# Performance work log

Hardware: AMD Instinct MI355X
Metric: run time of the kernel (lower is better)

## Reference

```python
import jax, jax.numpy as jnp
from jax import lax

D_MODEL = 1024
BATCH = 2
SEQ = 8192
DEPTH = 2
DEC_BATCH = 32
DEC_SEQ = 32

A_HEADS = 8
A_HEAD_DIM = 64
DA = A_HEADS * A_HEAD_DIM
W_LORA = 64
A_LORA = 64
V_LORA = 32
G_LORA = 160
RWKV_COLS = 3 * DA + W_LORA + A_LORA + G_LORA
B_HEADS = 4
B_KEY_DIM = 128
B_VAL_DIM = 128
BK = B_HEADS * B_KEY_DIM
DB = B_HEADS * B_VAL_DIM
HGRN_COLS = 2 * BK + 2 * DB
GATE_COLS = 2 * D_MODEL
P_TOTAL = RWKV_COLS + HGRN_COLS + GATE_COLS
D_FF = 4 * D_MODEL
HGRN_BLOCK = 16
RMS_EPS = 1e-6
GN_EPS = 64e-5


def rmsnorm(x, w):
    xf = x.astype(jnp.float32)
    y = xf * lax.rsqrt(jnp.mean(xf * xf, axis=-1, keepdims=True) + RMS_EPS)
    return (y * w.astype(jnp.float32)).astype(x.dtype)


def rwkv7_recurrence(r, w, k, v, a, b, s0):
    f32 = jnp.float32
    xs = tuple(jnp.moveaxis(t.astype(f32), 1, 0) for t in (r, w, k, v, a, b))

    def step(s, inp):
        r_t, w_t, k_t, v_t, a_t, b_t = inp
        sa = jnp.einsum('bhvk,bhk->bhv', s, a_t)
        s = s * w_t[:, :, None, :] + sa[..., None] * b_t[:, :, None, :] + v_t[..., None] * k_t[:, :, None, :]
        return s, jnp.einsum('bhvk,bhk->bhv', s, r_t)

    s, ys = lax.scan(step, s0.astype(f32), xs)
    return jnp.moveaxis(ys, 0, 1), s


def hgrn2_chunked(q, k, v, logf, s0):
    f32 = jnp.float32
    bsz, t_len, n_h, _ = q.shape
    v_dim = v.shape[-1]
    pad = (-t_len) % HGRN_BLOCK

    def prep(t):
        t = jnp.pad(t.astype(f32), ((0, 0), (0, pad), (0, 0), (0, 0)))
        t = t.reshape(bsz, -1, HGRN_BLOCK, n_h, t.shape[-1])
        return jnp.transpose(t, (1, 0, 3, 2, 4))

    mask = jnp.tril(jnp.ones((HGRN_BLOCK, HGRN_BLOCK), dtype=bool))[:, :, None]

    def step(s, inp):
        qc, kc, vc, gc = inp
        g_cum = jnp.cumsum(gc, axis=2)
        diff = g_cum[:, :, :, None, :] - g_cum[:, :, None, :, :]
        decay = jnp.exp(jnp.where(mask, diff, -jnp.inf))
        att = jnp.einsum('bhtk,bhtsk,bhsk->bhts', qc, decay, kc)
        o = jnp.einsum('bhtk,bhkv->bhtv', qc * jnp.exp(g_cum), s) + jnp.einsum('bhts,bhsv->bhtv', att, vc)
        g_last = g_cum[:, :, -1:, :]
        s = jnp.exp(g_last[:, :, 0, :])[..., None] * s + jnp.einsum('bhsk,bhsv->bhkv', kc * jnp.exp(g_last - g_cum), vc)
        return s, o

    s, o = lax.scan(step, s0.astype(f32), (prep(q), prep(k), prep(v), prep(logf)))
    o = jnp.transpose(o, (1, 0, 3, 2, 4)).reshape(bsz, -1, n_h, v_dim)[:, :t_len]
    return o, s


def token_mixer(h, l, lb, shift_prev, s_rwkv, s_hgrn, v_first, p):
    f32 = jnp.float32
    bsz, t_len, _ = h.shape
    proj = h @ p['w_in'][l]
    rw = proj[..., :RWKV_COLS]
    hg = proj[..., RWKV_COLS:RWKV_COLS + HGRN_COLS]
    gates = jax.nn.sigmoid(proj[..., RWKV_COLS + HGRN_COLS:])

    prev = jnp.concatenate([shift_prev[:, None, :].astype(rw.dtype), rw[:, :-1]], axis=1)
    rw_mix = rw + (prev - rw) * p['rwkv_mu'][l]
    r, k, v, wl, al, gl = jnp.split(rw_mix, [DA, 2 * DA, 3 * DA, 3 * DA + W_LORA, 3 * DA + W_LORA + A_LORA], axis=-1)
    w_raw = (p['rwkv_w0'][l] + jnp.tanh(wl) @ p['rwkv_w2'][l]).astype(f32)
    decay = jnp.exp(-jnp.exp(-jax.nn.softplus(-w_raw) - 0.5))
    a = jax.nn.sigmoid((p['rwkv_a0'][l] + al @ p['rwkv_a2'][l]).astype(f32))
    g = jax.nn.sigmoid(gl) @ p['rwkv_g2'][l]
    if l == 0:
        v_first = v
    else:
        vg = jax.nn.sigmoid(p['rwkv_v0'][l - 1] + (v @ p['rwkv_vres_w1'][l - 1]) @ p['rwkv_vres_w2'][l - 1])
        v = v + (v_first - v) * vg

    def heads(t):
        return t.reshape(bsz, t_len, A_HEADS, A_HEAD_DIM).astype(f32)

    r_h, v_h, a_h, w_h = heads(r), heads(v), heads(a), heads(decay)
    kk = heads(k * p['rwkv_k_k'][l])
    kk = kk * lax.rsqrt(jnp.maximum(jnp.sum(kk * kk, axis=-1, keepdims=True), 1e-24))
    k_a = p['rwkv_k_a'][l].astype(f32).reshape(A_HEADS, A_HEAD_DIM)
    k_h = heads(k) * (1.0 + (a_h - 1.0) * k_a)
    y, s_rwkv_new = rwkv7_recurrence(r_h, w_h, k_h, v_h, -kk, kk * a_h, s_rwkv)
    g_mean = jnp.mean(y, axis=-1, keepdims=True)
    g_var = jnp.mean(jnp.square(y - g_mean), axis=-1, keepdims=True)
    y = (y - g_mean) * lax.rsqrt(g_var + GN_EPS) * p['rwkv_ln_w'][l].astype(f32).reshape(A_HEADS, A_HEAD_DIM) \
        + p['rwkv_ln_b'][l].astype(f32).reshape(A_HEADS, A_HEAD_DIM)
    y = y + jnp.sum(r_h * k_h * p['rwkv_r_k'][l].astype(f32), axis=-1, keepdims=True) * v_h
    y_a = (y.reshape(bsz, t_len, DA).astype(h.dtype) * g) @ p['w_out_a'][l]

    q, fz, i_in, og = jnp.split(hg, [BK, 2 * BK, 2 * BK + DB], axis=-1)
    f = lb + (1.0 - lb) * jax.nn.sigmoid(fz.astype(f32))

    def bheads(t, d):
        return t.reshape(bsz, t_len, B_HEADS, d)

    o, s_hgrn_new = hgrn2_chunked(bheads(jax.nn.silu(q), B_KEY_DIM), bheads(1.0 - f, B_KEY_DIM),
                                  bheads(i_in, B_VAL_DIM), bheads(jnp.log(f), B_KEY_DIM), s_hgrn)
    o = o * lax.rsqrt(jnp.mean(o * o, axis=-1, keepdims=True) + RMS_EPS)
    o = o.reshape(bsz, t_len, DB).astype(h.dtype) * p['hgrn_norm_w'][l] * jax.nn.silu(og)
    y_b = o @ p['w_out_b'][l]

    mix = (gates[..., :D_MODEL] * y_a + gates[..., D_MODEL:] * y_b) @ p['w_out'][l]
    return mix, v_first, rw[:, -1], s_rwkv_new.astype(h.dtype), s_hgrn_new.astype(h.dtype)


def trunk(x, state_shift, state_rwkv, state_hgrn, p):
    lb_soft = jax.nn.softmax(p['hgrn_lb_logits'].astype(jnp.float32), axis=0)
    lb_all = jnp.cumsum(lb_soft, axis=0) - lb_soft[0]
    v_first = None
    shifts, rwkv_states, hgrn_states = [], [], []
    for l in range(DEPTH):
        h = rmsnorm(x, p['norm_mix'][l])
        mix, v_first, sh, sa, sb = token_mixer(h, l, lb_all[l], state_shift[l], state_rwkv[l], state_hgrn[l], v_first, p)
        x = x + mix
        h = rmsnorm(x, p['norm_ffn'][l])
        x = x + jnp.square(jax.nn.relu(h @ p['w_ffn_up'][l])) @ p['w_ffn_down'][l]
        shifts.append(sh)
        rwkv_states.append(sa)
        hgrn_states.append(sb)
    y = rmsnorm(x, p['norm_final'])
    return y, jnp.stack(shifts), jnp.stack(rwkv_states), jnp.stack(hgrn_states)


def setup_inputs(seed: int = 0) -> dict:
    key = jax.random.key(seed)
    ks = iter(jax.random.split(key, 40))
    f32 = jnp.float32

    def nrm(shape, scale):
        return jax.random.normal(next(ks), shape, f32) * scale

    def gain(shape):
        return 1.0 + nrm(shape, 0.02)

    return {
        'x_prompt': nrm((BATCH, SEQ, D_MODEL), 1.0),
        'x_sample': nrm((DEC_BATCH, DEC_SEQ, D_MODEL), 1.0),
        'state_shift': nrm((DEPTH, DEC_BATCH, RWKV_COLS), 1.0),
        'state_rwkv': nrm((DEPTH, DEC_BATCH, A_HEADS, A_HEAD_DIM, A_HEAD_DIM), 0.2),
        'state_hgrn': nrm((DEPTH, DEC_BATCH, B_HEADS, B_KEY_DIM, B_VAL_DIM), 0.5),
        'norm_mix': gain((DEPTH, D_MODEL)),
        'w_in': nrm((DEPTH, D_MODEL, P_TOTAL), D_MODEL ** -0.5),
        'rwkv_mu': jax.random.uniform(next(ks), (DEPTH, RWKV_COLS), f32, 0.2, 0.8),
        'rwkv_w0': jax.random.uniform(next(ks), (DEPTH, DA), f32, -6.0, 1.0),
        'rwkv_w2': nrm((DEPTH, W_LORA, DA), 0.1 * W_LORA ** -0.5),
        'rwkv_a0': nrm((DEPTH, DA), 0.1),
        'rwkv_a2': nrm((DEPTH, A_LORA, DA), 0.1 * A_LORA ** -0.5),
        'rwkv_g2': nrm((DEPTH, G_LORA, DA), G_LORA ** -0.5),
        'rwkv_v0': 1.0 + nrm((DEPTH - 1, DA), 0.1),
        'rwkv_vres_w1': nrm((DEPTH - 1, DA, V_LORA), DA ** -0.5),
        'rwkv_vres_w2': nrm((DEPTH - 1, V_LORA, DA), 0.1 * V_LORA ** -0.5),
        'rwkv_k_k': 0.85 + nrm((DEPTH, DA), 0.02),
        'rwkv_k_a': gain((DEPTH, DA)),
        'rwkv_r_k': nrm((DEPTH, A_HEADS, A_HEAD_DIM), 0.1),
        'rwkv_ln_w': gain((DEPTH, DA)),
        'rwkv_ln_b': nrm((DEPTH, DA), 0.02),
        'hgrn_lb_logits': nrm((DEPTH, BK), 0.1),
        'hgrn_norm_w': gain((DEPTH, DB)),
        'w_out_a': nrm((DEPTH, DA, D_MODEL), DA ** -0.5),
        'w_out_b': nrm((DEPTH, DB, D_MODEL), DB ** -0.5),
        'w_out': nrm((DEPTH, D_MODEL, D_MODEL), D_MODEL ** -0.5),
        'norm_ffn': gain((DEPTH, D_MODEL)),
        'w_ffn_up': nrm((DEPTH, D_MODEL, D_FF), D_MODEL ** -0.5),
        'w_ffn_down': nrm((DEPTH, D_FF, D_MODEL), D_FF ** -0.5),
        'norm_final': gain((D_MODEL,)),
    }


def reference(x_prompt, x_sample, state_shift, state_rwkv, state_hgrn, norm_mix, w_in, rwkv_mu, rwkv_w0, rwkv_w2,
              rwkv_a0, rwkv_a2, rwkv_g2, rwkv_v0, rwkv_vres_w1, rwkv_vres_w2, rwkv_k_k, rwkv_k_a, rwkv_r_k,
              rwkv_ln_w, rwkv_ln_b, hgrn_lb_logits, hgrn_norm_w, w_out_a, w_out_b, w_out, norm_ffn, w_ffn_up,
              w_ffn_down, norm_final):
    p = dict(norm_mix=norm_mix, w_in=w_in, rwkv_mu=rwkv_mu, rwkv_w0=rwkv_w0, rwkv_w2=rwkv_w2, rwkv_a0=rwkv_a0,
             rwkv_a2=rwkv_a2, rwkv_g2=rwkv_g2, rwkv_v0=rwkv_v0, rwkv_vres_w1=rwkv_vres_w1,
             rwkv_vres_w2=rwkv_vres_w2, rwkv_k_k=rwkv_k_k, rwkv_k_a=rwkv_k_a, rwkv_r_k=rwkv_r_k,
             rwkv_ln_w=rwkv_ln_w, rwkv_ln_b=rwkv_ln_b, hgrn_lb_logits=hgrn_lb_logits, hgrn_norm_w=hgrn_norm_w,
             w_out_a=w_out_a, w_out_b=w_out_b, w_out=w_out, norm_ffn=norm_ffn, w_ffn_up=w_ffn_up,
             w_ffn_down=w_ffn_down, norm_final=norm_final)
    dt = x_prompt.dtype
    bp = x_prompt.shape[0]
    zero_shift = jnp.zeros((DEPTH, bp, RWKV_COLS), dt)
    zero_rwkv = jnp.zeros((DEPTH, bp, A_HEADS, A_HEAD_DIM, A_HEAD_DIM), dt)
    zero_hgrn = jnp.zeros((DEPTH, bp, B_HEADS, B_KEY_DIM, B_VAL_DIM), dt)
    y_prompt, shift_p, rwkv_p, hgrn_p = trunk(x_prompt, zero_shift, zero_rwkv, zero_hgrn, p)
    y_sample, shift_s, rwkv_s, hgrn_s = trunk(x_sample, state_shift, state_rwkv, state_hgrn, p)
    return (y_prompt, y_sample, shift_p, rwkv_p, hgrn_p, shift_s, rwkv_s, hgrn_s)
```

## Files before the change

kernel.hip:

```cpp
#include <hip/hip_runtime.h>
#include <hip/hip_cooperative_groups.h>
#include <cstdio>
namespace cg = cooperative_groups;
#define VRES 1
namespace pg8 {
#define PG8_LAS __attribute__((address_space(3)))
typedef unsigned short bf16_t;
typedef short bf16x8 __attribute__((ext_vector_type(8)));
typedef float f32x4 __attribute__((ext_vector_type(4)));
typedef unsigned u32x4 __attribute__((ext_vector_type(4)));
constexpr int BM = 256, BK = 64, HALF = 128, HTB = HALF * BK * 2  , STAGE_BYTES = 8 * HTB, NXCD = 8, WGM = 8;

__host__ __device__ __forceinline__ int lds_byte(int r, int c) { const int st = (r >> 4) * 2 + (c >> 5), rr = r & 15, cc = c & 31, ob = rr * 64 + cc * 2; return st * 1024 + (ob ^ (((ob >> 9) & 1) << 5)); }
__host__ __device__ __forceinline__ void stage_rc(int b, int& R, int& C) { const int st = b / 1024, sb = b % 1024, swz = sb ^ (((sb >> 9) & 1) << 5); R = (st >> 1) * 16 + swz / 64; C = (st & 1) * 32 + (swz % 64) / 2; }
__host__ __device__ __forceinline__ int perm32(int rho) { const int n = rho >> 4, i = rho & 15; return 8 * (i >> 2) + 4 * n + (i & 3); }

struct Unit { int pm, pn; };
struct Gemm { const bf16_t* A; const bf16_t* Bt; int M, N, K, ld; };

struct StaticOrder {
    int nM, nN, nwg, G, c;
    __host__ __device__ void init(int M, int N, int G_, int c_) { nM = M / BM; nN = N / BM; nwg = nM * nN; G = G_; c = c_; }
    __host__ __device__ bool next(int i, Unit& u) const {
        const long L = (long)i * G + c; if (L >= nwg) return false;
// ... 140 lines not shown
#define XB_XGEN(j)  (2304 + 64 * (j))
#define XB_TOP      3328
#define XB_TOPGEN   3392
#define XCD_BAR_WORDS 3456
#define XB_SPIN_CAP (1u << 18)

__device__ __forceinline__ unsigned xb_ld(unsigned* p)              { return __hip_atomic_load(p, __ATOMIC_RELAXED, __HIP_MEMORY_SCOPE_AGENT); }
__device__ __forceinline__ unsigned xb_add(unsigned* p, unsigned v) { return __hip_atomic_fetch_add(p, v, __ATOMIC_RELAXED, __HIP_MEMORY_SCOPE_AGENT); }
__device__ __forceinline__ unsigned xb_xcc_id() { return (unsigned)__builtin_amdgcn_s_getreg((3 << 11) | 20) & 0xFu; }
#define XB_SPIN(cond, bar) do { unsigned _sp = 0; while (cond) { __builtin_amdgcn_s_sleep(1); \
    if ((++_sp & 255u) == 0u) { if (xb_ld(&(bar)[XB_TMO])) break; if (_sp > XB_SPIN_CAP) { atomicAdd(&(bar)[XB_TMO], 1u); break; } } } } while (0)

struct XcdBarrier {
    unsigned* bar; unsigned x;
    volatile LAS unsigned* st;
};

__device__ __forceinline__ XcdBarrier xcd_barrier_post(unsigned* bar, volatile LAS unsigned* st) {
    XcdBarrier b; b.bar = bar; b.x = xb_xcc_id(); b.st = st;
    if (threadIdx.x == 0) (void)xb_add(&bar[XB_XCNT(b.x)], 1u);
    return b;
}
__device__ __forceinline__ void xcd_barrier_complete(unsigned* bar, unsigned x, unsigned& nloc, unsigned& nx) {
    const unsigned G = gridDim.x * gridDim.y * gridDim.z;
    unsigned sum, cnt, mine, sp = 0u;
    for (;;) {
        sum = 0u; cnt = 0u; mine = 0u;
#pragma unroll
        for (unsigned j = 0; j < 16; ++j) { const unsigned c = xb_ld(&bar[XB_XCNT(j)]); sum += c; cnt += (c > 0u) ? 1u : 0u; mine = (j == x) ? c : mine; }
        if (sum == G) break;
        __builtin_amdgcn_s_sleep(1);
        if ((++sp & 255u) == 0u) { if (xb_ld(&bar[XB_TMO])) break; if (sp > XB_SPIN_CAP) { atomicAdd(&bar[XB_TMO], 1u); break; } }
    }
    nloc = mine > 0u ? mine : 1u; nx = cnt > 0u ? cnt : 1u;
}

__device__ __forceinline__ void xcd_barrier(const XcdBarrier& b) {
    asm volatile("s_waitcnt vmcnt(0)" ::: "memory");
    __syncthreads();
    if (threadIdx.x == 0) {
        unsigned* bar = b.bar;
        __builtin_amdgcn_s_waitcnt(0);
        unsigned nloc = b.st[0], nx = b.st[1];
        if (nloc == 0u) { xcd_barrier_complete(bar, b.x, nloc, nx); b.st[0] = nloc; b.st[1] = nx; }
        const unsigned old = xb_add(&bar[XB_XSUB(b.x)], 1u);
        const unsigned gen = old / nloc;
        if (old + 1u == (gen + 1u) * nloc) {
            __builtin_amdgcn_fence(__ATOMIC_RELEASE, "agent");
            asm volatile("s_waitcnt vmcnt(0)" ::: "memory");
            const unsigned og = xb_add(&bar[XB_TOP], 1u);
            const unsigned tg = og / nx;
            if (og + 1u == (tg + 1u) * nx) xb_add(&bar[XB_TOPGEN], 1u);
            else XB_SPIN(xb_ld(&bar[XB_TOPGEN]) == tg, bar);
            __builtin_amdgcn_fence(__ATOMIC_ACQUIRE, "agent");
            xb_add(&bar[XB_XGEN(b.x)], 1u);
            asm volatile("s_waitcnt vmcnt(0)" ::: "memory");
        } else {
            XB_SPIN(xb_ld(&bar[XB_XGEN(b.x)]) == gen, bar);
            __builtin_amdgcn_fence(__ATOMIC_ACQUIRE, "agent");
            asm volatile("s_waitcnt vmcnt(0)" ::: "memory");
        }
    }
    __syncthreads();
}


__device__ __forceinline__ float bf2f(unsigned short b) { return __uint_as_float((unsigned)b << 16); }
__device__ __forceinline__ unsigned short f2bf(float f) { unsigned u = __float_as_uint(f); u += 0x7FFFu + ((u >> 16) & 1u); return (unsigned short)(u >> 16); }
__device__ __forceinline__ float sigm(float x) { return __builtin_amdgcn_rcpf(1.0f + __expf(-x)); }
__device__ __forceinline__ float tanh_fast(float x) { return 1.0f - 2.0f * __builtin_amdgcn_rcpf(1.0f + __expf(2.0f * x)); }
__device__ __forceinline__ float rdl(float x, int i) { return __uint_as_float(__builtin_amdgcn_readlane(__float_as_uint(x), i)); }
__device__ __forceinline__ float wsum(float x) {
#pragma unroll
    for (int o = 32; o; o >>= 1) x += __shfl_xor(x, o);
    return x; }
__device__ __forceinline__ float lo16(unsigned w) { return __uint_as_float(w << 16); }
__device__ __forceinline__ float hi16(unsigned w) { return __uint_as_float(w & 0xffff0000u); }
__device__ __forceinline__ float rstd_of(const float* rowss, int row) { return rsqrtf(rowss[row] * (1.0f / 1024.0f) + 1e-6f); }

template <int MODE> struct EpiBf {
    static constexpr bool PERM = true, AFTER_DRAIN = false;
    bf16_t* O; int ldc; const float* rowss;
    __device__ __forceinline__ void operator()(const f32x4 (&acc)[2][2][4][2], const pg8::Unit& u, int wr, int wc, int fr, int fq) const {
        const int row0 = u.pm * 256 + wr * 64 + fr, col0 = u.pn * 256 + wc * 32 + 8 * fq;
#pragma unroll
        for (int ai = 0; ai < 2; ++ai)
#pragma unroll
            for (int m = 0; m < 4; ++m) {
                const int row = row0 + ai * 128 + m * 16;
                const float s = (MODE == 2) ? 1.0f : rstd_of(rowss, row);
                bf16_t* rowp = O + (size_t)row * ldc + col0;
#pragma unroll
                for (int bj = 0; bj < 2; ++bj) {
                    f32x4 v0 = acc[ai][bj][m][0] * s, v1 = acc[ai][bj][m][1] * s;
                    if (MODE == 1) {
#pragma unroll
                        for (int j = 0; j < 4; ++j) { const float a = fmaxf(v0[j], 0.f), b = fmaxf(v1[j], 0.f); v0[j] = a * a; v1[j] = b * b; } }
                    u32x4 w; w.x = cvt_pk_bf16(v0[0], v0[1]); w.y = cvt_pk_bf16(v0[2], v0[3]); w.z = cvt_pk_bf16(v1[0], v1[1]); w.w = cvt_pk_bf16(v1[2], v1[3]);
                    *(u32x4*)(rowp + bj * 128) = w; } }
    }
};
template <int ACC> struct EpiGate {
    static constexpr bool PERM = true, AFTER_DRAIN = false;
    bf16_t* M; const bf16_t* Tm; const float* rowss;
    __device__ __forceinline__ void operator()(const f32x4 (&acc)[2][2][4][2], const pg8::Unit& u, int wr, int wc, int fr, int fq) const {
        const int row0 = u.pm * 256 + wr * 64 + fr, col0 = u.pn * 256 + wc * 32 + 8 * fq;
#pragma unroll
        for (int ai = 0; ai < 2; ++ai)
#pragma unroll
            for (int m = 0; m < 4; ++m) {
                const int row = row0 + ai * 128 + m * 16;
                const float s = rstd_of(rowss, row);
#pragma unroll
                for (int bj = 0; bj < 2; ++bj) {
                    const size_t off = (size_t)row * 1024 + col0 + bj * 128;
                    const u32x4 tv = *(const u32x4*)(Tm + off);
                    u32x4 pv = (u32x4){0u, 0u, 0u, 0u};
                    if (ACC) pv = *(const u32x4*)(M + off);
                    const f32x4 a0 = acc[ai][bj][m][0] * s, a1 = acc[ai][bj][m][1] * s;
                    float o[8];
                    o[0] = sigm(a0[0]) * lo16(tv.x); o[1] = sigm(a0[1]) * hi16(tv.x); o[2] = sigm(a0[2]) * lo16(tv.y); o[3] = sigm(a0[3]) * hi16(tv.y);
                    o[4] = sigm(a1[0]) * lo16(tv.z); o[5] = sigm(a1[1]) * hi16(tv.z); o[6] = sigm(a1[2]) * lo16(tv.w); o[7] = sigm(a1[3]) * hi16(tv.w);
                    if (ACC) { o[0] += lo16(pv.x); o[1] += hi16(pv.x); o[2] += lo16(pv.y); o[3] += hi16(pv.y); o[4] += lo16(pv.z); o[5] += hi16(pv.z); o[6] += lo16(pv.w); o[7] += hi16(pv.w); }
                    u32x4 w; w.x = cvt_pk_bf16(o[0], o[1]); w.y = cvt_pk_bf16(o[2], o[3]); w.z = cvt_pk_bf16(o[4], o[5]); w.w = cvt_pk_bf16(o[6], o[7]);
                    *(u32x4*)(M + off) = w; } }
    }
};
struct EpiResid {
    static constexpr bool PERM = false, AFTER_DRAIN = false;
    float* X; bf16_t* XB; float* rowss_out; const float* Xp0; const float* Xs0;
    __device__ __forceinline__ void operator()(const f32x4 (&acc)[2][2][4][2], const pg8::Unit& u, int wr, int wc, int fr, int fq) const {
        const int row0 = u.pm * 256 + wr * 64 + fr, col0 = u.pn * 256 + wc * 32 + 4 * fq;
#pragma unroll
        for (int ai = 0; ai < 2; ++ai)
#pragma unroll
            for (int m = 0; m < 4; ++m) {
                const int row = row0 + ai * 128 + m * 16;
                float* xp = X + (size_t)row * 1024 + col0; bf16_t* bp = XB + (size_t)row * 1024 + col0;
                const float* xi = Xp0 ? (row < T_P ? Xp0 + (size_t)row * 1024 + col0 : Xs0 + (size_t)(row - T_P) * 1024 + col0) : xp;
                float ss = 0.f;
#pragma unroll
                for (int bj = 0; bj < 2; ++bj)
#pragma unroll
                    for (int n = 0; n < 2; ++n) {
                        f32x4 xv = *(const f32x4*)(xi + bj * 128 + n * 16) + acc[ai][bj][m][n];
                        *(f32x4*)(xp + bj * 128 + n * 16) = xv;
                        ss += (xv[0] * xv[0] + xv[1] * xv[1]) + (xv[2] * xv[2] + xv[3] * xv[3]);
                        u32x2 w; w.x = cvt_pk_bf16(xv[0], xv[1]); w.y = cvt_pk_bf16(xv[2], xv[3]);
                        *(u32x2*)(bp + bj * 128 + n * 16) = w; }
                ss += __shfl_xor(ss, 16); ss += __shfl_xor(ss, 32);
                if (fq == 0) atomicAdd(rowss_out + row, ss); }
    }
};
template <class Epi> __device__ __forceinline__ void run_gemm(LAS unsigned char* lds, const bf16_t* A, const bf16_t* Bt, int N, int K, const Epi& E) {
    pg8::StaticOrder S; S.init(T_ALL, N, (int)gridDim.x, bidx());
    pg8::Gemm g; g.A = A; g.Bt = Bt; g.M = T_ALL; g.N = N; g.K = K; g.ld = K;
    pg8::gemm_phase<Epi, pg8::StaticOrder, false>(lds, g, S, E, nullptr);
}


struct OneUnit { int pm, pn, valid;
    __device__ bool next(int i, pg8::Unit& u) const { if (i != 0 || !valid) return false; u.pm = pm; u.pn = pn; return true; }
    __device__ __forceinline__ void a_ready(const pg8::Unit&) const {}
    __device__ __forceinline__ void done(const pg8::Unit&) const {} };
struct EpiPartial {
    static constexpr bool PERM = false, AFTER_DRAIN = false;
    float* PART;
    __device__ __forceinline__ void operator()(const f32x4 (&acc)[2][2][4][2], const pg8::Unit& u, int wr, int wc, int fr, int fq) const {
        const int row0 = (u.pm - 64) * 256 + wr * 64 + fr, col0 = u.pn * 256 + wc * 32 + 4 * fq;
#pragma unroll
        for (int ai = 0; ai < 2; ++ai)
#pragma unroll
            for (int m = 0; m < 4; ++m) { float* xp = PART + (size_t)(row0 + ai * 128 + m * 16) * 1024 + col0;
#pragma unroll
                for (int bj = 0; bj < 2; ++bj)
#pragma unroll
                    for (int n = 0; n < 2; ++n) *(f32x4*)(xp + bj * 128 + n * 16) = acc[ai][bj][m][n]; }
    }
};
constexpr size_t OFF_PART = OFF_B + 4 * SLOT;
__device__ __forceinline__ void run_ffn_down(LAS unsigned char* lds, const bf16_t* HID, const bf16_t* WDN, const EpiResid& E, float* PART) {
    { pg8::StaticOrder S; S.init(T_P, 1024, (int)gridDim.x, bidx());
      pg8::Gemm g; g.A = HID; g.Bt = WDN; g.M = T_P; g.N = 1024; g.K = 4096; g.ld = 4096;
      pg8::gemm_phase<EpiResid, pg8::StaticOrder, false>(lds, g, S, E, nullptr); }
    { const int t = bidx(); OneUnit S; S.valid = t < 128; const int sl = t & 7, u = (t >> 3) & 15; S.pm = 64 + (u >> 2); S.pn = u & 3;
      pg8::Gemm g; g.A = HID + sl * 512; g.Bt = WDN + sl * 512; g.M = T_ALL; g.N = 1024; g.K = 512; g.ld = 4096;
      EpiPartial EA; EA.PART = PART + (size_t)sl * 1024 * 1024;
      pg8::gemm_phase<EpiPartial, OneUnit, false>(lds, g, S, EA, nullptr); }
}
__device__ void finalize_sample(const Ctx& p, float* rowss_out) {
    unsigned char* ws = uptr(p.ws); bf16_t* XB = (bf16_t*)(ws + OFF_XB); const float* PART = (const float*)(ws + OFF_PART);
    const int tid = tidx(); const int wave = __builtin_amdgcn_readfirstlane(tid >> 6), lane = tid & 63;
    for (int row = T_P + bidx() * 8 + wave; row < T_ALL; row += gridDim.x * 8) {
        float* src = p.out + (size_t)row * 1024; const float* pr = PART + (size_t)(row - T_P) * 1024; float ss = 0.f;
#pragma unroll
        for (int i = 0; i < 4; ++i) { const int c = i * 256 + lane * 4; float4 v = *(const float4*)(src + c);
#pragma unroll
            for (int sl = 0; sl < 8; ++sl) { const float4 q = *(const float4*)(pr + (size_t)sl * 1024 * 1024 + c); v.x += q.x; v.y += q.y; v.z += q.z; v.w += q.w; }
            *(float4*)(src + c) = v;
            ss += v.x * v.x + v.y * v.y + v.z * v.z + v.w * v.w; u32x2 w; w.x = cvt_pk_bf16(v.x, v.y); w.y = cvt_pk_bf16(v.z, v.w); *(u32x2*)(XB + (size_t)row * 1024 + c) = w; }
        ss = wsum(ss); if (lane == 0) rowss_out[row] = ss;
    }
}
__device__ void conv_T(const float* __restrict__ src, int ld, int s0, int cnt, int K, const float* __restrict__ scale, bf16_t* __restrict__ dst, int d0, LAS unsigned char* lds, int vb, int nvb) {
    LAS float* ts = (LAS float*)lds;
    const int tid = tidx(); const int nkt = K / 256, ntile = (cnt / 32) * nkt;
    if (vb < 0) return;
    for (int tile = vb; tile < ntile; tile += nvb) {
        const int n0 = (tile / nkt) * 32, k0 = (tile % nkt) * 256;
        { const int kk = tid >> 3, nq = tid & 7; float4 v[4]; float sc[4];
#pragma unroll
          for (int r = 0; r < 4; ++r) { v[r] = *(const float4*)(src + (size_t)(k0 + r * 64 + kk) * ld + s0 + n0 + nq * 4); sc[r] = scale ? scale[k0 + r * 64 + kk] : 1.0f; }
#pragma unroll
          for (int r = 0; r < 4; ++r) { LAS float* q = ts + (nq * 4) * 257 + r * 64 + kk; q[0] = v[r].x * sc[r]; q[257] = v[r].y * sc[r]; q[514] = v[r].z * sc[r]; q[771] = v[r].w * sc[r]; } }
        __syncthreads();
        { const int n = tid >> 4, kq = tid & 15;
#pragma unroll
          for (int r = 0; r < 4; ++r) { const LAS float* q = ts + n * 257 + r * 64 + kq * 4; u32x2 w; w.x = cvt_pk_bf16(q[0], q[1]); w.y = cvt_pk_bf16(q[2], q[3]);
            *(u32x2*)(dst + (size_t)(d0 + n0 + n) * K + k0 + r * 64 + kq * 4) = w; } }
        __syncthreads();
    }
}
__device__ void conv_small(const float* __restrict__ src, int ld, int cnt, int K, bf16_t* __restrict__ dst, int vb, int nvb) {
    if (vb < 0) return;
    for (int i = vb * 512 + tidx(); i < cnt * K; i += nvb * 512) { const int c = i / K, j = i % K; dst[i] = f2bf(src[(size_t)j * ld + c]); }
}
__device__ void phase_convert_early(const Ctx& p, int l, LAS unsigned char* lds, int vb, int nvb) {
    unsigned char* ws = uptr(p.ws);
    const float* win = INP(p, 6) + (size_t)l * 1024 * 5920; const float* nm = INP(p, 5) + l * 1024;
    conv_T(win, 5920, 0, 1824, 1024, nm, (bf16_t*)(ws + OFF_WRW), 0, lds, vb, nvb);
    { u32x4* z = (u32x4*)(ws + OFF_WRW + (size_t)1824 * 1024 * 2); const int n = 224 * 1024 * 2 / 16;
      unsigned zz = 0u; asm volatile("" : "+v"(zz));
      if (vb >= 0) for (int i = vb * 512 + tidx(); i < n; i += nvb * 512) z[i] = (u32x4){zz, zz, zz, zz}; }
    conv_small(INP(p, 9) + (size_t)l * 64 * 512, 512, 512, 64, (bf16_t*)(ws + OFF_SM + SM_W2T), vb, nvb);
    conv_small(INP(p, 11) + (size_t)l * 64 * 512, 512, 512, 64, (bf16_t*)(ws + OFF_SM + SM_A2T), vb, nvb);
    conv_small(INP(p, 12) + (size_t)l * 160 * 512, 512, 512, 160, (bf16_t*)(ws + OFF_SM + SM_G2T), vb, nvb);
    if (l == 1) {
        conv_small(INP(p, 14), 32, 32, 512, (bf16_t*)(ws + OFF_SM + SM_V1T), vb, nvb);
        conv_small(INP(p, 15), 512, 512, 32, (bf16_t*)(ws + OFF_SM + SM_V2T), vb, nvb);
    }
}
__device__ void phase_convert_hg(const Ctx& p, int l, LAS unsigned char* lds, int vb, int nvb) {
    unsigned char* ws = uptr(p.ws);
    conv_T(INP(p, 6) + (size_t)l * 1024 * 5920, 5920, 1824, 2048, 1024, INP(p, 5) + l * 1024, (bf16_t*)(ws + OFF_WHG), 0, lds, vb, nvb);
}
__device__ void phase_convert_late(const Ctx& p, int l, LAS unsigned char* lds, int vb, int nvb) {
    unsigned char* ws = uptr(p.ws);
    const float* win = INP(p, 6) + (size_t)l * 1024 * 5920; const float* nm = INP(p, 5) + l * 1024;
    conv_T(win, 5920, 3872, 1024, 1024, nm, (bf16_t*)(ws + OFF_WGA), 0, lds, vb, nvb);
    conv_T(win, 5920, 4896, 1024, 1024, nm, (bf16_t*)(ws + OFF_WGB), 0, lds, vb, nvb);
    conv_T(INP(p, 23) + (size_t)l * 512 * 1024, 1024, 0, 1024, 512, nullptr, (bf16_t*)(ws + OFF_WOA), 0, lds, vb, nvb);
    conv_T(INP(p, 24) + (size_t)l * 512 * 1024, 1024, 0, 1024, 512, nullptr, (bf16_t*)(ws + OFF_WOB), 0, lds, vb, nvb);
    conv_T(INP(p, 25) + (size_t)l * 1024 * 1024, 1024, 0, 1024, 1024, nullptr, (bf16_t*)(ws + OFF_WO), 0, lds, vb, nvb);
    conv_T(INP(p, 27) + (size_t)l * 1024 * 4096, 4096, 0, 4096, 1024, INP(p, 26) + l * 1024, (bf16_t*)(ws + OFF_WUP), 0, lds, vb, nvb);
    conv_T(INP(p, 28) + (size_t)l * 4096 * 1024, 1024, 0, 1024, 4096, nullptr, (bf16_t*)(ws + OFF_WDN), 0, lds, vb, nvb);
}
__device__ void phase_x0(const Ctx& p) {
    const int tid = tidx(); const int wave = __builtin_amdgcn_readfirstlane(tid >> 6), lane = tid & 63;
    unsigned char* ws = uptr(p.ws);
    float* rowss = (float*)(ws + OFF_SM + SM_ROWSS); bf16_t* XB = (bf16_t*)(ws + OFF_XB);
    for (int row = bidx() * 8 + wave; row < T_ALL; row += gridDim.x * 8) {
        const float* src = row < T_P ? INP(p, 0) + (size_t)row * 1024 : INP(p, 1) + (size_t)(row - T_P) * 1024;
        float ss = 0.f;
#pragma unroll
        for (int i = 0; i < 4; ++i) { const int c = i * 256 + lane * 4; const float4 v = *(const float4*)(src + c);
            ss += v.x * v.x + v.y * v.y + v.z * v.z + v.w * v.w; u32x2 w; w.x = cvt_pk_bf16(v.x, v.y); w.y = cvt_pk_bf16(v.z, v.w); *(u32x2*)(XB + (size_t)row * 1024 + c) = w; }
        ss = wsum(ss); if (lane == 0) rowss[row] = ss;
    }
    for (int i = bidx() * 512 + tidx(); i < 4 * T_ALL; i += gridDim.x * 512) rowss[T_ALL + i] = 0.f;
}
__device__ __forceinline__ u32x2 pack4(float a, float b, float c, float d) { u32x2 w; w.x = cvt_pk_bf16(a, b); w.y = cvt_pk_bf16(c, d); return w; }
__device__ void phase_prep(const Ctx& p, int l, LAS unsigned char* lds) {
    constexpr int MXS = 1832, MIDS = 40;
    unsigned char* ws = uptr(p.ws);
    const bf16_t* PR = (const bf16_t*)(ws + OFF_A);
    LAS bf16_t* MX = (LAS bf16_t*)lds; LAS bf16_t* MID = (LAS bf16_t*)(lds + 32 * MXS * 2);
    const int tid = tidx(); const int wave = __builtin_amdgcn_readfirstlane(tid >> 6), lane = tid & 63, fr = lane & 15, fq = lane >> 4;
    const float* mu = INP(p, 7) + l * 1824;
    const bf16_t* w2T = (const bf16_t*)(ws + OFF_SM + SM_W2T); const bf16_t* a2T = (const bf16_t*)(ws + OFF_SM + SM_A2T); const bf16_t* g2T = (const bf16_t*)(ws + OFF_SM + SM_G2T);
    const bf16_t* v1T = (const bf16_t*)(ws + OFF_SM + SM_V1T); const bf16_t* v2T = (const bf16_t*)(ws + OFF_SM + SM_V2T);
    bf16_t* oR = (bf16_t*)(ws + OFF_B); bf16_t* oV = (bf16_t*)(l == 0 ? ws + OFF_V0 : ws + OFF_B + SLOT); bf16_t* oE = (bf16_t*)(ws + OFF_B + 2 * SLOT);
    bf16_t* oK = (bf16_t*)(ws + OFF_B + 3 * SLOT); bf16_t* oA = (bf16_t*)(ws + OFF_B + 4 * SLOT); bf16_t* oB = (bf16_t*)(ws + OFF_B + 5 * SLOT);
    bf16_t* oG = (bf16_t*)(ws + OFF_G); const bf16_t* V0 = (const bf16_t*)(ws + OFF_V0);
    float* bonus = (float*)(ws + OFF_SM + SM_BONUS);
    const float* w0 = INP(p, 8) + l * 512; const float* a0 = INP(p, 10) + l * 512; const float* kkp = INP(p, 16) + l * 512; const float* kap = INP(p, 17) + l * 512; const float* rkp = INP(p, 18) + l * 512;
    const float* v0p = INP(p, 13);
    for (int ti = bidx(); ti < T_ALL / 32; ti += gridDim.x) {
        const int t0 = ti * 32;
        if (tid < 456) {
            const int cgp = tid % 228, rh = tid / 228, c0 = cgp * 8, rstart = rh * 16;
            float prev[8], m8[8];
            { const float4 a = *(const float4*)(mu + c0), b = *(const float4*)(mu + c0 + 4); m8[0] = a.x; m8[1] = a.y; m8[2] = a.z; m8[3] = a.w; m8[4] = b.x; m8[5] = b.y; m8[6] = b.z; m8[7] = b.w; }
            const bool seq_start = (rh == 0) && (t0 >= T_P || (t0 % 8192) == 0);
            if (seq_start) {
                if (t0 >= T_P) { const float* sp = INP(p, 2) + ((size_t)l * 32 + (t0 - T_P) / 32) * 1824 + c0;
#pragma unroll
                    for (int j = 0; j < 8; ++j) prev[j] = sp[j]; }
                else {
#pragma unroll
                    for (int j = 0; j < 8; ++j) prev[j] = 0.f; }
            } else {
                const u32x4 w = *(const u32x4*)(PR + (size_t)(t0 + rstart - 1) * 2048 + c0);
                prev[0] = lo16(w.x); prev[1] = hi16(w.x); prev[2] = lo16(w.y); prev[3] = hi16(w.y); prev[4] = lo16(w.z); prev[5] = hi16(w.z); prev[6] = lo16(w.w); prev[7] = hi16(w.w);
            }
            const int fn = c0 < 1536 ? 0 : (c0 < 1600 ? 1 : (c0 < 1664 ? 0 : 2));
#pragma unroll 1
            for (int r8 = 0; r8 < 16; r8 += 8) {
            u32x4 wrow[8];
#pragma unroll
            for (int r = 0; r < 8; ++r) wrow[r] = *(const u32x4*)(PR + (size_t)(t0 + rstart + r8 + r) * 2048 + c0);
#pragma unroll
            for (int rr = 0; rr < 8; ++rr) {
                const int r = r8 + rr; const u32x4 w = wrow[rr];
                float cur[8], o[8];
                cur[0] = lo16(w.x); cur[1] = hi16(w.x); cur[2] = lo16(w.y); cur[3] = hi16(w.y); cur[4] = lo16(w.z); cur[5] = hi16(w.z); cur[6] = lo16(w.w); cur[7] = hi16(w.w);
#pragma unroll
                for (int j = 0; j < 8; ++j) { float x = cur[j] + (prev[j] - cur[j]) * m8[j]; if (fn == 1) x = tanh_fast(x); else if (fn == 2) x = sigm(x); o[j] = x; prev[j] = cur[j]; }
                u32x4 q; q.x = cvt_pk_bf16(o[0], o[1]); q.y = cvt_pk_bf16(o[2], o[3]); q.z = cvt_pk_bf16(o[4], o[5]); q.w = cvt_pk_bf16(o[6], o[7]);
                *(LAS u32x4*)(MX + (rstart + r) * MXS + c0) = q;
            }
            }
            if (rh == 1) {
                const bool last = t0 >= T_P || ((t0 + 32) % 8192) == 0;
                if (last) { float* dst = t0 >= T_P ? p.out + O_SHS + ((size_t)l * 32 + (t0 - T_P) / 32) * 1824 + c0 : p.out + O_SHP + ((size_t)l * 2 + t0 / 8192) * 1824 + c0;
#pragma unroll
                    for (int j = 0; j < 8; ++j) dst[j] = prev[j]; }
            }
        }
        __syncthreads();
        if (l == 1 && VRES && VRES != 2) {
            if (wave < 4) {
                const int tt = wave & 1, ot = wave >> 1; f32x4 acc = (f32x4){0.f, 0.f, 0.f, 0.f};
#pragma unroll 4
                for (int ks = 0; ks < 16; ++ks) {
                    const bf16x8 X = *(const bf16x8*)(v1T + (ot * 16 + fr) * 512 + ks * 32 + fq * 8);
                    const bf16x8 Y = *(const LAS bf16x8*)(MX + (tt * 16 + fr) * MXS + 1024 + ks * 32 + fq * 8);
                    acc = __builtin_amdgcn_mfma_f32_16x16x32_bf16(X, Y, acc, 0, 0, 0); }
                *(LAS u32x2*)(MID + (tt * 16 + fr) * MIDS + ot * 16 + 4 * fq) = pack4(acc[0], acc[1], acc[2], acc[3]);
            }
            __syncthreads();
        }
// ... 327 lines not shown
        }
    }
}
__device__ void phase_hgrn_chain(const Ctx& p, int l) {
    unsigned char* ws = uptr(p.ws);
    float* UCH = (float*)(ws + OFF_B + 3 * SLOT); const float* PGH = (const float*)(ws + OFF_SM + SM_PGH);
    for (int gid = bidx() * 512 + tidx(); gid < 131072; gid += gridDim.x * 512) {
        const int b = gid >> 16, h = (gid >> 14) & 3, k = (gid >> 7) & 127, v = gid & 127;
        float s = 0.f;
        for (int c0 = 0; c0 < 64; c0 += 8) {
            float u[8], pg[8];
#pragma unroll
            for (int j = 0; j < 8; ++j) { const size_t idx = (size_t)(b * 64 + c0 + j) * 4 + h; u[j] = UCH[idx * 16384 + k * 128 + v]; pg[j] = PGH[idx * 128 + k]; }
#pragma unroll
            for (int j = 0; j < 8; ++j) { const size_t idx = (size_t)(b * 64 + c0 + j) * 4 + h; UCH[idx * 16384 + k * 128 + v] = s; s = fmaf(pg[j], s, u[j]); }
        }
        p.out[O_HGP + (((size_t)l * 2 + b) * 4 + h) * 16384 + k * 128 + v] = s;
    }
}
__device__ void phase_hgrn_fix(const Ctx& p, int l, LAS unsigned char* lds) {
    unsigned char* ws = uptr(p.ws);
    const bf16_t* PH = (const bf16_t*)(ws + OFF_A); const bf16_t* OH = (const bf16_t*)(ws + OFF_B + 2 * SLOT); const float* UCH = (const float*)(ws + OFF_B + 3 * SLOT);
    const float* PGC = (const float*)(ws + OFF_PGC); const bf16_t* OH1 = (const bf16_t*)(ws + OFF_B + 5 * SLOT);
    bf16_t* YB = (bf16_t*)(ws + OFF_B + SLOT);
    const int tid = tidx(); const int wave = __builtin_amdgcn_readfirstlane(tid >> 6), lane = tid & 63, fr = lane & 15, fq = lane >> 4;
    const float* nw = INP(p, 22) + l * 512;
    constexpr int QS = 136;
    LAS bf16_t* QT = (LAS bf16_t*)(lds + wave * 16384);
    for (int item = bidx() * 8 + wave; item < 2048; item += gridDim.x * 8) {
        const int tq = item & 3, idx = item >> 2, h = idx & 3, c = (idx >> 2) & 63, b = idx >> 8;
        const float lbl = lb_of(p, l, h * 128 + lane), lbh = lb_of(p, l, h * 128 + 64 + lane);
        const int tbase = b * 8192 + c * 128 + tq * 32;
        float rl = 1.f, rh = 1.f;
        if (tq) { rl = PGC[(size_t)idx * 384 + (tq - 1) * 128 + lane]; rh = PGC[(size_t)idx * 384 + (tq - 1) * 128 + 64 + lane]; }
        const bf16_t* row = PH + (size_t)tbase * 2048 + h * 128 + lane;
#pragma unroll 1
        for (int t8 = 0; t8 < 32; t8 += 8) {
            unsigned short rq[8][4];
#pragma unroll
            for (int j = 0; j < 8; ++j) { const bf16_t* r = row + (size_t)(t8 + j) * 2048; rq[j][0] = r[0]; rq[j][1] = r[64]; rq[j][2] = r[512]; rq[j][3] = r[576]; }
#pragma unroll
            for (int j = 0; j < 8; ++j) {
                const float ql = bf2f(rq[j][0]), qh = bf2f(rq[j][1]);
                rl *= lbl + (1.0f - lbl) * sigm(bf2f(rq[j][2])); rh *= lbh + (1.0f - lbh) * sigm(bf2f(rq[j][3]));
                QT[(t8 + j) * QS + lane] = f2bf(ql * sigm(ql) * rl); QT[(t8 + j) * QS + 64 + lane] = f2bf(qh * sigm(qh) * rh);
            }
        }
        f32x4 acc[8][2];
        const float* sb = UCH + (size_t)idx * 16384 + fr;
#pragma unroll
        for (int vt = 0; vt < 8; ++vt) {
            acc[vt][0] = (f32x4){0.f, 0.f, 0.f, 0.f}; acc[vt][1] = (f32x4){0.f, 0.f, 0.f, 0.f};
#pragma unroll
            for (int ks = 0; ks < 4; ++ks) {
                const float* sp = sb + (size_t)(ks * 32 + fq * 8) * 128 + vt * 16;
                u32x4 w; w.x = cvt_pk_bf16(sp[0], sp[128]); w.y = cvt_pk_bf16(sp[256], sp[384]); w.z = cvt_pk_bf16(sp[512], sp[640]); w.w = cvt_pk_bf16(sp[768], sp[896]);
                const bf16x8 X = __builtin_bit_cast(bf16x8, w);
                acc[vt][0] = __builtin_amdgcn_mfma_f32_16x16x32_bf16(X, *(const LAS bf16x8*)(QT + fr * QS + ks * 32 + fq * 8), acc[vt][0], 0, 0, 0);
                acc[vt][1] = __builtin_amdgcn_mfma_f32_16x16x32_bf16(X, *(const LAS bf16x8*)(QT + (16 + fr) * QS + ks * 32 + fq * 8), acc[vt][1], 0, 0, 0);
            }
        }
#pragma unroll
        for (int tt = 0; tt < 2; ++tt) {
            const int t = tbase + tt * 16 + fr;
            const bf16_t* op = OH + (size_t)t * 512 + h * 128 + 4 * fq; const bf16_t* op1 = OH1 + (size_t)t * 512 + h * 128 + 4 * fq; const bf16_t* gp = PH + (size_t)t * 2048 + 1536 + h * 128 + 4 * fq;
            float o[8][4]; float ss = 0.f;
#pragma unroll
            for (int vt = 0; vt < 8; ++vt) { const u32x2 ow = *(const u32x2*)(op + vt * 16), ox = *(const u32x2*)(op1 + vt * 16);
                o[vt][0] = acc[vt][tt][0] + (lo16(ow.x) + lo16(ox.x)); o[vt][1] = acc[vt][tt][1] + (hi16(ow.x) + hi16(ox.x)); o[vt][2] = acc[vt][tt][2] + (lo16(ow.y) + lo16(ox.y)); o[vt][3] = acc[vt][tt][3] + (hi16(ow.y) + hi16(ox.y));
                ss += (o[vt][0] * o[vt][0] + o[vt][1] * o[vt][1]) + (o[vt][2] * o[vt][2] + o[vt][3] * o[vt][3]); }
            ss += __shfl_xor(ss, 16); ss += __shfl_xor(ss, 32);
            const float rs = rsqrtf(ss * (1.0f / 128.0f) + 1e-6f);
#pragma unroll
            for (int vt = 0; vt < 8; ++vt) { const u32x2 gw = *(const u32x2*)(gp + vt * 16); const float4 n4 = *(const float4*)(nw + h * 128 + vt * 16 + 4 * fq);
                const float g4[4] = {lo16(gw.x), hi16(gw.x), lo16(gw.y), hi16(gw.y)}, nn[4] = {n4.x, n4.y, n4.z, n4.w}; float r[4];
#pragma unroll
                for (int e = 0; e < 4; ++e) r[e] = o[vt][e] * rs * nn[e] * g4[e] * sigm(g4[e]);
                *(u32x2*)(YB + (size_t)t * 512 + h * 128 + vt * 16 + 4 * fq) = pack4(r[0], r[1], r[2], r[3]); }
        }
    }
    if (wave == 0) {
        for (int item = bidx(); item < 128; item += gridDim.x) {
            const int s = item >> 2, h = item & 3;
            const float nw0 = nw[h * 128 + lane], nw1 = nw[h * 128 + 64 + lane];
#pragma unroll 4
            for (int tt = 0; tt < 32; ++tt) {
                const int t = T_P + s * 32 + tt;
                const float o0 = bf2f(OH[(size_t)t * 512 + h * 128 + lane]) + bf2f(OH1[(size_t)t * 512 + h * 128 + lane]), o1 = bf2f(OH[(size_t)t * 512 + h * 128 + 64 + lane]) + bf2f(OH1[(size_t)t * 512 + h * 128 + 64 + lane]);
                const float g0 = bf2f(PH[(size_t)t * 2048 + 1536 + h * 128 + lane]), g1 = bf2f(PH[(size_t)t * 2048 + 1536 + h * 128 + 64 + lane]);
                const float rs = rsqrtf(wsum_fast(o0 * o0 + o1 * o1) * (1.0f / 128.0f) + 1e-6f);
                YB[(size_t)t * 512 + h * 128 + lane] = f2bf(o0 * rs * nw0 * g0 * sigm(g0));
                YB[(size_t)t * 512 + h * 128 + 64 + lane] = f2bf(o1 * rs * nw1 * g1 * sigm(g1));
            }
        }
    }
}
__device__ void phase_final(const Ctx& p) {
    const int tid = tidx(); const int wave = __builtin_amdgcn_readfirstlane(tid >> 6), lane = tid & 63;
    const float* nf = INP(p, 29); const float* PART = (const float*)(uptr(p.ws) + OFF_PART);
    for (int row = bidx() * 8 + wave; row < T_ALL; row += gridDim.x * 8) {
        float* xp = p.out + (size_t)row * 1024; float4 v[4]; float ss = 0.f;
#pragma unroll
        for (int i = 0; i < 4; ++i) { v[i] = *(const float4*)(xp + i * 256 + lane * 4);
            if (row >= T_P) { const float* pr = PART + (size_t)(row - T_P) * 1024 + i * 256 + lane * 4;
#pragma unroll
                for (int sl = 0; sl < 8; ++sl) { const float4 q = *(const float4*)(pr + (size_t)sl * 1024 * 1024); v[i].x += q.x; v[i].y += q.y; v[i].z += q.z; v[i].w += q.w; } }
            ss += v[i].x * v[i].x + v[i].y * v[i].y + v[i].z * v[i].z + v[i].w * v[i].w; }
        const float s = rsqrtf(wsum(ss) * (1.0f / 1024.0f) + 1e-6f);
#pragma unroll
        for (int i = 0; i < 4; ++i) { const int c = i * 256 + lane * 4; const float4 w = *(const float4*)(nf + c);
            v[i].x *= s * w.x; v[i].y *= s * w.y; v[i].z *= s * w.z; v[i].w *= s * w.w; *(float4*)(xp + c) = v[i]; }
    }
}
#define VRES 1
#define GEMM_PRO unsigned char* ws = uptr(p.ws); float* rowss = (float*)(ws + OFF_SM + SM_ROWSS); bf16_t* XB = (bf16_t*)(ws + OFF_XB); \
    const float* rs_mix = rowss + (size_t)(2 * l) * T_ALL; float* rs_ffn = rowss + (size_t)(2 * l + 1) * T_ALL; float* rs_next = rowss + (size_t)(2 * l + 2) * T_ALL; (void)rs_mix; (void)rs_ffn; (void)rs_next; (void)XB
__global__ void __launch_bounds__(512, 2) mega_fwd(Params prm) {
    extern __shared__ __attribute__((aligned(16))) unsigned char lds_raw[];
    LAS unsigned char* lds = (LAS unsigned char*)lds_raw;
    cg::grid_group grid = cg::this_grid();
    Ctx p; p.ws = prm.ws; p.out = prm.out;
    { unsigned long long* tb = (unsigned long long*)(prm.ws + OFF_SM + SM_TBL + (size_t)blockIdx.x * 256);
      if (threadIdx.x == 0) {
#define TB(i) tb[i] = (unsigned long long)prm.in[i];
          TB(0) TB(1) TB(2) TB(3) TB(4) TB(5) TB(6) TB(7) TB(8) TB(9) TB(10) TB(11) TB(12) TB(13) TB(14) TB(15) TB(16) TB(17) TB(18) TB(19) TB(20) TB(21) TB(22) TB(23) TB(24) TB(25) TB(26) TB(27) TB(28) TB(29)
#undef TB
      }
      __threadfence_block(); __syncthreads();
      p.tbl = tb; }
    volatile LAS unsigned* xst = (volatile LAS unsigned*)(lds + 131072);
    if (threadIdx.x < 2) xst[threadIdx.x] = 0u;
    __syncthreads();
    XcdBarrier xb = xcd_barrier_post((unsigned*)(prm.ws + OFF_SM + SM_BAR), xst);
    grid.sync();
    phase_x0(p);
#pragma unroll 1
    for (int ph = 0; ph < 28; ++ph) {
        const int l = ph >= 14 ? 1 : 0, k = ph - 14 * l;
        switch (k) {
        case 0: if (l == 1) { GEMM_PRO; finalize_sample(p, rowss + (size_t)2 * T_ALL); } else phase_convert_early(p, 0, lds, bidx(), (int)gridDim.x); break;
        case 1: { GEMM_PRO; EpiBf<0> E; E.O = (bf16_t*)(ws + OFF_A); E.ldc = 2048; E.rowss = rs_mix; run_gemm(lds, XB, (const bf16_t*)(ws + OFF_WRW), 2048, 1024, E);
                  { const int b = bidx(); phase_convert_hg(p, l, lds, b >= 32 ? b - 32 : -1, (int)gridDim.x - 32); } } break;
        case 2: phase_prep(p, l, lds); break;
        case 3: phase_rwkv_scan(p, l, lds); break;
        case 4: phase_rwkv_chain(p, l); break;
        case 5: phase_rwkv_fix(p, l); break;
        case 6: { GEMM_PRO; EpiBf<0> E; E.O = (bf16_t*)(ws + OFF_A); E.ldc = 2048; E.rowss = rs_mix; run_gemm(lds, XB, (const bf16_t*)(ws + OFF_WHG), 2048, 1024, E);
                  { const int b = bidx(); phase_convert_late(p, l, lds, b >= 32 ? b - 32 : -1, (int)gridDim.x - 32); } } break;
        case 7: phase_hgrn_scan(p, l, lds); break;
        case 8: phase_hgrn_chain(p, l); break;
        case 9: phase_hgrn_fix(p, l, lds); break;
        case 10: {
            GEMM_PRO; bf16_t* TA = (bf16_t*)(ws + OFF_A); bf16_t* TB = (bf16_t*)(ws + OFF_A + 34 * MiB);
            { EpiBf<2> E; E.O = TA; E.ldc = 1024; E.rowss = nullptr; run_gemm(lds, (const bf16_t*)(ws + OFF_B), (const bf16_t*)(ws + OFF_WOA), 1024, 512, E); }
            { EpiGate<0> E; E.M = TA; E.Tm = TA; E.rowss = rs_mix; run_gemm(lds, XB, (const bf16_t*)(ws + OFF_WGA), 1024, 1024, E); }
            { EpiBf<2> E; E.O = TB; E.ldc = 1024; E.rowss = nullptr; run_gemm(lds, (const bf16_t*)(ws + OFF_B + SLOT), (const bf16_t*)(ws + OFF_WOB), 1024, 512, E); }
            { EpiGate<1> E; E.M = TA; E.Tm = TB; E.rowss = rs_mix; run_gemm(lds, XB, (const bf16_t*)(ws + OFF_WGB), 1024, 1024, E); }
        } break;
        case 11: { GEMM_PRO; EpiResid E; E.X = p.out; E.XB = XB; E.rowss_out = rs_ffn; E.Xp0 = l == 0 ? INP(p, 0) : nullptr; E.Xs0 = l == 0 ? INP(p, 1) : nullptr; run_gemm(lds, (const bf16_t*)(ws + OFF_A), (const bf16_t*)(ws + OFF_WO), 1024, 1024, E);
                   if (l == 0) { const int b = bidx(); phase_convert_early(p, 1, lds, b >= 16 ? b - 16 : -1, (int)gridDim.x - 16); } } break;
        case 12: { GEMM_PRO; EpiBf<1> E; E.O = (bf16_t*)(ws + OFF_A); E.ldc = 4096; E.rowss = rs_ffn; run_gemm(lds, XB, (const bf16_t*)(ws + OFF_WUP), 4096, 1024, E); } break;
        default: { GEMM_PRO; EpiResid E; E.X = p.out; E.XB = XB; E.rowss_out = rs_next; E.Xp0 = nullptr; E.Xs0 = nullptr; run_ffn_down(lds, (const bf16_t*)(ws + OFF_A), (const bf16_t*)(ws + OFF_WDN), E, (float*)(ws + OFF_PART)); } break;
        }
        xcd_barrier(xb);
    }
    phase_final(p);
}

extern "C" void kernel_launch(void* const* d_in, const int* in_sizes, int n_in, void* d_out, int out_size, void* d_ws, size_t ws_size, hipStream_t stream) {
    constexpr int LDS_BYTES = 131072 + 64;
    static int grid_blocks = 0;
    if (grid_blocks == 0) {
        int dev = 0, cus = 0, per_cu = 0;
        hipGetDevice(&dev);
        hipDeviceGetAttribute(&cus, hipDeviceAttributeMultiprocessorCount, dev);
        hipFuncSetAttribute((const void*)mega_fwd, hipFuncAttributeMaxDynamicSharedMemorySize, LDS_BYTES);
        hipOccupancyMaxActiveBlocksPerMultiprocessor(&per_cu, (const void*)mega_fwd, 512, LDS_BYTES);
        if (per_cu < 1) per_cu = 1;
        grid_blocks = cus;
        if (n_in != 30 || ws_size < WS_NEED) { fprintf(stderr, "kernel_launch: unexpected n_in %d / ws_size %zu\n", n_in, ws_size); }
    }
    if (hipMemsetAsync((unsigned char*)d_ws + OFF_SM + SM_BAR, 0, XCD_BAR_WORDS * 4, stream) != hipSuccess) fprintf(stderr, "memset failed\n");
    Params p{};
    for (int i = 0; i < 30; ++i) p.in[i] = (const float*)d_in[i];
    p.out = (float*)d_out; p.ws = (unsigned char*)d_ws;
    void* args[] = {&p};
    hipError_t e = hipLaunchCooperativeKernel((const void*)mega_fwd, dim3(grid_blocks), dim3(512), args, LDS_BYTES, stream);
    if (e != hipSuccess) fprintf(stderr, "cooperative launch failed: %s (grid %d)\n", hipGetErrorString(e), grid_blocks);
}
```

Before: 2.999 ms.

## Split-K the sample-row gate GEMMs across blocks and combine partials

In phase 10, the four gate-related GEMMs now cover only the prompt rows. The 1024 sample rows are handled by 192 single-tile split-K tasks whose fp32 partials go to workspace. After an extra grid barrier, a combine pass sums the partials, applies the sigmoid gates with the RMS scale, and writes bf16 into TA. The aim is to spread the small sample tail across more blocks instead of leaving it as underfilled tiles in each GEMM. The cost is an added barrier, a partial-sum round trip through memory (about 48 MB of fp32), and extra workspace use.

```diff
diff --git a/kernel.hip b/kernel.hip
--- a/kernel.hip
+++ b/kernel.hip
@@ -316,9 +316,9 @@
                 if (fq == 0) atomicAdd(rowss_out + row, ss); }
     }
 };
-template <class Epi> __device__ __forceinline__ void run_gemm(LAS unsigned char* lds, const bf16_t* A, const bf16_t* Bt, int N, int K, const Epi& E) {
-    pg8::StaticOrder S; S.init(T_ALL, N, (int)gridDim.x, bidx());
-    pg8::Gemm g; g.A = A; g.Bt = Bt; g.M = T_ALL; g.N = N; g.K = K; g.ld = K;
+template <class Epi> __device__ __forceinline__ void run_gemm(LAS unsigned char* lds, const bf16_t* A, const bf16_t* Bt, int N, int K, const Epi& E, int Mrows = T_ALL) {
+    pg8::StaticOrder S; S.init(Mrows, N, (int)gridDim.x, bidx());
+    pg8::Gemm g; g.A = A; g.Bt = Bt; g.M = Mrows; g.N = N; g.K = K; g.ld = K;
     pg8::gemm_phase<Epi, pg8::StaticOrder, false>(lds, g, S, E, nullptr);
 }
 
@@ -351,6 +351,43 @@
       pg8::Gemm g; g.A = HID + sl * 512; g.Bt = WDN + sl * 512; g.M = T_ALL; g.N = 1024; g.K = 512; g.ld = 4096;
       EpiPartial EA; EA.PART = PART + (size_t)sl * 1024 * 1024;
       pg8::gemm_phase<EpiPartial, OneUnit, false>(lds, g, S, EA, nullptr); }
+}
+constexpr size_t OFF_GPART = OFF_B + 2 * SLOT;
+__device__ __forceinline__ void run_gate_sample_tasks(LAS unsigned char* lds, unsigned char* ws) {
+    const int t = bidx(); OneUnit S; S.valid = t < 192;
+    const bf16_t* A; const bf16_t* Bt; int ld, slot, u, sl;
+    if (t < 32)       { u = t >> 1; sl = t & 1; A = (const bf16_t*)(ws + OFF_B); Bt = (const bf16_t*)(ws + OFF_WOA); ld = 512; slot = sl; }
+    else if (t < 64)  { u = (t - 32) >> 1; sl = t & 1; A = (const bf16_t*)(ws + OFF_B + SLOT); Bt = (const bf16_t*)(ws + OFF_WOB); ld = 512; slot = 2 + sl; }
+    else if (t < 128) { u = (t - 64) >> 2; sl = t & 3; A = (const bf16_t*)(ws + OFF_XB); Bt = (const bf16_t*)(ws + OFF_WGA); ld = 1024; slot = 4 + sl; }
+    else              { u = ((t - 128) >> 2) & 15; sl = t & 3; A = (const bf16_t*)(ws + OFF_XB); Bt = (const bf16_t*)(ws + OFF_WGB); ld = 1024; slot = 8 + sl; }
+    S.pm = 64 + (u >> 2); S.pn = u & 3;
+    pg8::Gemm g; g.A = A + sl * 256; g.Bt = Bt + sl * 256; g.M = T_ALL; g.N = 1024; g.K = 256; g.ld = ld;
+    EpiPartial EA; EA.PART = (float*)(ws + OFF_GPART) + (size_t)slot * 1024 * 1024;
+    pg8::gemm_phase<EpiPartial, OneUnit, false>(lds, g, S, EA, nullptr);
+}
+__device__ void gate_combine(unsigned char* ws, const float* rs_mix) {
+    const float* P = (const float*)(ws + OFF_GPART); bf16_t* TA = (bf16_t*)(ws + OFF_A);
+    constexpr size_t MM = (size_t)1024 * 1024;
+    for (int idx = bidx() * 512 + tidx(); idx < 131072; idx += gridDim.x * 512) {
+        const int row = idx >> 7, c8 = (idx & 127) * 8; const size_t o = (size_t)row * 1024 + c8;
+        const float s = rstd_of(rs_mix, T_P + row);
+        float m[8];
+#pragma unroll
+        for (int hf = 0; hf < 2; ++hf) {
+            const size_t oo = o + hf * 4;
+            const float4 ta0 = *(const float4*)(P + oo), ta1 = *(const float4*)(P + MM + oo), tb0 = *(const float4*)(P + 2 * MM + oo), tb1 = *(const float4*)(P + 3 * MM + oo);
+            float4 ga = *(const float4*)(P + 4 * MM + oo), gb = *(const float4*)(P + 8 * MM + oo);
+#pragma unroll
+            for (int j = 1; j < 4; ++j) { const float4 x = *(const float4*)(P + (4 + j) * MM + oo), y = *(const float4*)(P + (8 + j) * MM + oo);
+                ga.x += x.x; ga.y += x.y; ga.z += x.z; ga.w += x.w; gb.x += y.x; gb.y += y.y; gb.z += y.z; gb.w += y.w; }
+            m[hf * 4 + 0] = sigm(ga.x * s) * (ta0.x + ta1.x) + sigm(gb.x * s) * (tb0.x + tb1.x);
+            m[hf * 4 + 1] = sigm(ga.y * s) * (ta0.y + ta1.y) + sigm(gb.y * s) * (tb0.y + tb1.y);
+            m[hf * 4 + 2] = sigm(ga.z * s) * (ta0.z + ta1.z) + sigm(gb.z * s) * (tb0.z + tb1.z);
+            m[hf * 4 + 3] = sigm(ga.w * s) * (ta0.w + ta1.w) + sigm(gb.w * s) * (tb0.w + tb1.w);
+        }
+        u32x4 w; w.x = cvt_pk_bf16(m[0], m[1]); w.y = cvt_pk_bf16(m[2], m[3]); w.z = cvt_pk_bf16(m[4], m[5]); w.w = cvt_pk_bf16(m[6], m[7]);
+        *(u32x4*)(TA + (size_t)(T_P + row) * 1024 + c8) = w;
+    }
 }
 __device__ void finalize_sample(const Ctx& p, float* rowss_out) {
     unsigned char* ws = uptr(p.ws); bf16_t* XB = (bf16_t*)(ws + OFF_XB); const float* PART = (const float*)(ws + OFF_PART);
@@ -984,10 +1021,13 @@
         case 9: phase_hgrn_fix(p, l, lds); break;
         case 10: {
             GEMM_PRO; bf16_t* TA = (bf16_t*)(ws + OFF_A); bf16_t* TB = (bf16_t*)(ws + OFF_A + 34 * MiB);
-            { EpiBf<2> E; E.O = TA; E.ldc = 1024; E.rowss = nullptr; run_gemm(lds, (const bf16_t*)(ws + OFF_B), (const bf16_t*)(ws + OFF_WOA), 1024, 512, E); }
-            { EpiGate<0> E; E.M = TA; E.Tm = TA; E.rowss = rs_mix; run_gemm(lds, XB, (const bf16_t*)(ws + OFF_WGA), 1024, 1024, E); }
-            { EpiBf<2> E; E.O = TB; E.ldc = 1024; E.rowss = nullptr; run_gemm(lds, (const bf16_t*)(ws + OFF_B + SLOT), (const bf16_t*)(ws + OFF_WOB), 1024, 512, E); }
-            { EpiGate<1> E; E.M = TA; E.Tm = TB; E.rowss = rs_mix; run_gemm(lds, XB, (const bf16_t*)(ws + OFF_WGB), 1024, 1024, E); }
+            { EpiBf<2> E; E.O = TA; E.ldc = 1024; E.rowss = nullptr; run_gemm(lds, (const bf16_t*)(ws + OFF_B), (const bf16_t*)(ws + OFF_WOA), 1024, 512, E, T_P); }
+            { EpiGate<0> E; E.M = TA; E.Tm = TA; E.rowss = rs_mix; run_gemm(lds, XB, (const bf16_t*)(ws + OFF_WGA), 1024, 1024, E, T_P); }
+            { EpiBf<2> E; E.O = TB; E.ldc = 1024; E.rowss = nullptr; run_gemm(lds, (const bf16_t*)(ws + OFF_B + SLOT), (const bf16_t*)(ws + OFF_WOB), 1024, 512, E, T_P); }
+            { EpiGate<1> E; E.M = TA; E.Tm = TB; E.rowss = rs_mix; run_gemm(lds, XB, (const bf16_t*)(ws + OFF_WGB), 1024, 1024, E, T_P); }
+            run_gate_sample_tasks(lds, ws);
+            xcd_barrier(xb);
+            gate_combine(ws, rs_mix);
         } break;
         case 11: { GEMM_PRO; EpiResid E; E.X = p.out; E.XB = XB; E.rowss_out = rs_ffn; E.Xp0 = l == 0 ? INP(p, 0) : nullptr; E.Xs0 = l == 0 ? INP(p, 1) : nullptr; run_gemm(lds, (const bf16_t*)(ws + OFF_A), (const bf16_t*)(ws + OFF_WO), 1024, 1024, E);
                    if (l == 0) { const int b = bidx(); phase_convert_early(p, 1, lds, b >= 16 ? b - 16 : -1, (int)gridDim.x - 16); } } break;
```

After: 2.939 ms. 1.02x faster.
